# Kernel optimization log

Measured on AMD Instinct MI355X. Metric: run time of the kernel, lower is better.

The kernel has to match this reference:

```python
import math
import jax, jax.numpy as jnp
from jax import lax
import numpy as np

D_MODEL = 2048
BATCH = 4
SEQ = 4096
DEPTH = 4

HEAD_DIM = 128
BR_WIDTH = 1024
N_BRANCH = 3
ROPE_THETA = 500000.0
ROPE_DIM = HEAD_DIM // 4
Q_BLOCK = 128
EPS = 1e-6
NEG_INF = -1e30
FORCE_SCORE = 1e6

DIFF_HEADS = BR_WIDTH // (2 * HEAD_DIM)
DIFF_NORM_EPS = 1e-5
NSA_HEADS = BR_WIDTH // HEAD_DIM
NSA_GROUPS = 2
NSA_REP = NSA_HEADS // NSA_GROUPS
CMP_LEN = 32
CMP_STRIDE = 16
SLC_LEN = 64
SLC_TOPK = 16
WINDOW = 512
SLC_Q_CHUNK = 64
SB_HEADS = BR_WIDTH // HEAD_DIM

NSA_KV = NSA_GROUPS * HEAD_DIM
IN_SPLITS = (
    2 * DIFF_HEADS * HEAD_DIM, 2 * DIFF_HEADS * HEAD_DIM, BR_WIDTH, BR_WIDTH,
    BR_WIDTH, NSA_KV, NSA_KV, NSA_KV, NSA_KV, NSA_KV, NSA_KV, 3 * NSA_HEADS, BR_WIDTH,
    BR_WIDTH, BR_WIDTH, BR_WIDTH, BR_WIDTH,
    N_BRANCH * D_MODEL,
)
N_IN = sum(IN_SPLITS)


def rmsnorm(x, g, eps=EPS):
    xf = x.astype(jnp.float32)
    y = xf * lax.rsqrt(jnp.mean(xf * xf, axis=-1, keepdims=True) + eps)
    return (y * g.astype(jnp.float32)).astype(x.dtype)


def rope_tables(S):
    pos = jnp.arange(S, dtype=jnp.float32)
    inv = ROPE_THETA ** (-jnp.arange(0, ROPE_DIM, 2, dtype=jnp.float32) / ROPE_DIM)
    ang = pos[:, None] * inv[None, :]
    return jnp.cos(ang), jnp.sin(ang)


def partial_rope(x, cos, sin):
    half = ROPE_DIM // 2
    shape = (1, x.shape[1]) + (1,) * (x.ndim - 3) + (half,)
    cs = cos.reshape(shape).astype(x.dtype)
    sn = sin.reshape(shape).astype(x.dtype)
    x1, x2, xp = x[..., :half], x[..., half:ROPE_DIM], x[..., ROPE_DIM:]
    return jnp.concatenate([x1 * cs - x2 * sn, x2 * cs + x1 * sn, xp], axis=-1)


def diff_attention(q, k, v, lq1, lk1, lq2, lk2, norm_g, layer_idx):
    B, S, H = q.shape[0], q.shape[1], q.shape[2]
    nb = S // Q_BLOCK
    lam_init = 0.8 - 0.6 * math.exp(-0.3 * layer_idx)
    f32 = jnp.float32
    lam = (jnp.exp(jnp.sum(lq1.astype(f32) * lk1.astype(f32)))
           - jnp.exp(jnp.sum(lq2.astype(f32) * lk2.astype(f32))) + lam_init)
    scale = HEAD_DIM ** -0.5
    kpos = jnp.arange(S)
    qb = q.reshape(B, nb, Q_BLOCK, H, 2, HEAD_DIM).transpose(1, 0, 2, 3, 4, 5)

    def block(args):
        qblk, b = args
        s = jnp.einsum('bqhcd,bkhcd->bhcqk', qblk, k).astype(f32) * scale
        qpos = b * Q_BLOCK + jnp.arange(Q_BLOCK)
        s = jnp.where(kpos[None, :] <= qpos[:, None], s, NEG_INF)
        p = jax.nn.softmax(s, axis=-1)
        a = p[:, :, 0] - lam * p[:, :, 1]
        return jnp.einsum('bhqk,bkhe->bqhe', a.astype(v.dtype), v)

    o = lax.map(block, (qb, jnp.arange(nb)))
    o = o.transpose(1, 0, 2, 3, 4).reshape(B, S, H, 2 * HEAD_DIM)
    o = rmsnorm(o, norm_g, eps=DIFF_NORM_EPS) * (1.0 - lam_init)
    return o.reshape(B, S, H * 2 * HEAD_DIM)


def stick_breaking(q, k, v):
    B, S, H = q.shape[0], q.shape[1], q.shape[2]
    nb = S // Q_BLOCK
    scale = HEAD_DIM ** -0.5
    kpos = jnp.arange(S)
    qb = q.reshape(B, nb, Q_BLOCK, H, HEAD_DIM).transpose(1, 0, 2, 3, 4)

    def block(args):
        qblk, b = args
        z = jnp.einsum('bqhd,bkhd->bhqk', qblk, k).astype(jnp.float32) * scale
        qpos = b * Q_BLOCK + jnp.arange(Q_BLOCK)
        strict = kpos[None, :] < qpos[:, None]
        log_1m = jnp.where(strict, jax.nn.log_sigmoid(-z), 0.0)
        after = lax.cumsum(log_1m, axis=3, reverse=True) - log_1m
        a = jnp.where(strict, jnp.exp(jax.nn.log_sigmoid(z) + after), 0.0)
        return jnp.einsum('bhqk,bkhd->bqhd', a.astype(v.dtype), v)

    o = lax.map(block, (qb, jnp.arange(nb)))
    return o.transpose(1, 0, 2, 3, 4).reshape(B, S, H * HEAD_DIM)


def compress(x, pe, w1, w2):
    B, S, G, d = x.shape
    n_cmp = (S - CMP_LEN) // CMP_STRIDE + 1
    idx = CMP_STRIDE * jnp.arange(n_cmp)[:, None] + jnp.arange(CMP_LEN)[None, :]
    blk = x[:, idx] + pe[None, None, :, None, :]
    flat = blk.transpose(0, 1, 3, 2, 4).reshape(B, n_cmp, G, CMP_LEN * d)
    return jax.nn.silu(flat @ w1) @ w2


def nsa_attention(q, kc, vc, ks, vs, kw, vw, gate_logits, pe_k, w1_k, w2_k, pe_v, w1_v, w2_v):
    B, S = q.shape[0], q.shape[1]
    G, R, d = NSA_GROUPS, NSA_REP, HEAD_DIM
    f32 = jnp.float32
    scale = d ** -0.5
    qg = q.reshape(B, S, G, R, d)
    t = jnp.arange(S)

    kcmp = compress(kc, pe_k, w1_k, w2_k)
    vcmp = compress(vc, pe_v, w1_v, w2_v)
    n_cmp = kcmp.shape[1]
    cend = CMP_STRIDE * jnp.arange(n_cmp) + CMP_LEN - 1
    cvalid = cend[None, :] <= t[:, None]
    s = jnp.einsum('btgrd,bngd->bgrtn', qg, kcmp).astype(f32) * scale
    p_cmp = jnp.where(cvalid, jax.nn.softmax(jnp.where(cvalid, s, NEG_INF), axis=-1), 0.0)
    o_cmp = jnp.einsum('bgrtn,bngd->btgrd', p_cmp.astype(vcmp.dtype), vcmp)

    n_slc = S // SLC_LEN
    cstart = CMP_STRIDE * jnp.arange(n_cmp)
    sstart = SLC_LEN * jnp.arange(n_slc)
    overlap = ((cstart[:, None] < sstart[None, :] + SLC_LEN)
               & (cstart[:, None] + CMP_LEN > sstart[None, :])).astype(f32)
    imp = jnp.einsum('bgrtn,nj->bgtj', p_cmp, overlap)
    jj = jnp.arange(n_slc)
    tblk = t // SLC_LEN
    forced = (jj[None, :] == tblk[:, None]) | (jj[None, :] == 0)
    imp = jnp.where(forced, FORCE_SCORE, imp)
    imp = jnp.where(jj[None, :] <= tblk[:, None], imp, NEG_INF)
    n_sel = min(SLC_TOPK, n_slc)
    top_val, top_idx = lax.top_k(imp, n_sel)
    sel_ok = top_val > 0.5 * NEG_INF

    ks_blk = ks.reshape(B, n_slc, SLC_LEN, G, d).transpose(0, 3, 1, 2, 4)
    vs_blk = vs.reshape(B, n_slc, SLC_LEN, G, d).transpose(0, 3, 1, 2, 4)
    C = SLC_Q_CHUNK
    nc = S // C
    q_ch = qg.reshape(B, nc, C, G, R, d).transpose(1, 0, 3, 4, 2, 5)
    i_ch = top_idx.reshape(B, G, nc, C, n_sel).transpose(2, 0, 1, 3, 4)
    ok_ch = sel_ok.reshape(B, G, nc, C, n_sel).transpose(2, 0, 1, 3, 4)
    bi = jnp.arange(B)[:, None, None, None]
    gi = jnp.arange(G)[None, :, None, None]

    def sel_block(args):
        qc, ic, okc, cb = args
        kg = ks_blk[bi, gi, ic]
        vg = vs_blk[bi, gi, ic]
        sc = jnp.einsum('bgrcd,bgcnld->bgrcnl', qc, kg).astype(f32) * scale
        tpos = cb * C + jnp.arange(C)
        kpos = ic[..., None] * SLC_LEN + jnp.arange(SLC_LEN)
        ok = okc[..., None] & (kpos <= tpos[None, None, :, None, None])
        sc = jnp.where(ok[:, :, None], sc, NEG_INF)
        p = jax.nn.softmax(sc.reshape(B, G, R, C, n_sel * SLC_LEN), axis=-1)
        p = p.reshape(B, G, R, C, n_sel, SLC_LEN)
        return jnp.einsum('bgrcnl,bgcnld->bgrcd', p.astype(vg.dtype), vg)

    o_slc = lax.map(sel_block, (q_ch, i_ch, ok_ch, jnp.arange(nc)))
    o_slc = o_slc.transpose(1, 0, 4, 2, 3, 5).reshape(B, S, G, R, d)

    nb = S // Q_BLOCK
    span = WINDOW + Q_BLOCK
    kp = jnp.pad(kw, ((0, 0), (WINDOW, 0), (0, 0), (0, 0)))
    vp = jnp.pad(vw, ((0, 0), (WINDOW, 0), (0, 0), (0, 0)))
    widx = Q_BLOCK * jnp.arange(nb)[:, None] + jnp.arange(span)[None, :]
    kb, vb = kp[:, widx], vp[:, widx]
    qb = qg.reshape(B, nb, Q_BLOCK, G, R, d)
    sw = jnp.einsum('bnqgrd,bnkgd->bgrnqk', qb, kb).astype(f32) * scale
    tpos = Q_BLOCK * jnp.arange(nb)[:, None] + jnp.arange(Q_BLOCK)[None, :]
    kpos = (widx - WINDOW)[:, None, :]
    wok = (kpos <= tpos[:, :, None]) & (kpos > tpos[:, :, None] - WINDOW) & (kpos >= 0)
    pw = jax.nn.softmax(jnp.where(wok, sw, NEG_INF), axis=-1)
    o_win = jnp.einsum('bgrnqk,bnkgd->bnqgrd', pw.astype(vb.dtype), vb).reshape(B, S, G, R, d)

    g = jax.nn.sigmoid(gate_logits.reshape(B, S, G, R, 3))
    o = g[..., 0:1] * o_cmp + g[..., 1:2] * o_slc + g[..., 2:3] * o_win
    return o.reshape(B, S, NSA_HEADS * d)


def setup_inputs(seed: int = 0) -> dict:
    key = jax.random.key(seed)
    ks = jax.random.split(key, 20)
    f32 = jnp.float32

    def nrm(k, shape, s):
        return jax.random.normal(k, shape, f32) * s

    D = D_MODEL
    return {
        "x": nrm(ks[0], (BATCH, SEQ, D), 1.0),
        "c": nrm(ks[1], (BATCH, D), 1.0),
        "norm_pre_g": 1.0 + nrm(ks[2], (DEPTH, D), 0.05),
        "norm_post_g": 1.0 + nrm(ks[3], (DEPTH, D), 0.05),
        "w_ada": nrm(ks[4], (DEPTH, D, 3 * D), 0.5 * D ** -0.5),
        "b_ada": nrm(ks[5], (DEPTH, 3 * D), 0.01),
        "w_in": nrm(ks[6], (DEPTH, D, N_IN), D ** -0.5),
        "lambda_q1": nrm(ks[7], (DEPTH, HEAD_DIM), 0.1),
        "lambda_k1": nrm(ks[8], (DEPTH, HEAD_DIM), 0.1),
        "lambda_q2": nrm(ks[9], (DEPTH, HEAD_DIM), 0.1),
        "lambda_k2": nrm(ks[10], (DEPTH, HEAD_DIM), 0.1),
        "diff_norm_g": 1.0 + nrm(ks[11], (DEPTH, 2 * HEAD_DIM), 0.05),
        "cmp_pe_k": nrm(ks[12], (DEPTH, CMP_LEN, HEAD_DIM), 0.02),
        "cmp_w1_k": nrm(ks[13], (DEPTH, CMP_LEN * HEAD_DIM, HEAD_DIM), (CMP_LEN * HEAD_DIM) ** -0.5),
        "cmp_w2_k": nrm(ks[14], (DEPTH, HEAD_DIM, HEAD_DIM), HEAD_DIM ** -0.5),
        "cmp_pe_v": nrm(ks[15], (DEPTH, CMP_LEN, HEAD_DIM), 0.02),
        "cmp_w1_v": nrm(ks[16], (DEPTH, CMP_LEN * HEAD_DIM, HEAD_DIM), (CMP_LEN * HEAD_DIM) ** -0.5),
        "cmp_w2_v": nrm(ks[17], (DEPTH, HEAD_DIM, HEAD_DIM), HEAD_DIM ** -0.5),
        "w_branch": nrm(ks[18], (DEPTH, N_BRANCH, BR_WIDTH, D), BR_WIDTH ** -0.5),
        "w_out": nrm(ks[19], (DEPTH, D, D), D ** -0.5),
    }


def reference(x, c, norm_pre_g, norm_post_g, w_ada, b_ada, w_in, lambda_q1, lambda_k1,
              lambda_q2, lambda_k2, diff_norm_g, cmp_pe_k, cmp_w1_k, cmp_w2_k,
              cmp_pe_v, cmp_w1_v, cmp_w2_v, w_branch, w_out):
    B, S, D = x.shape
    cos, sin = rope_tables(S)
    split_points = [int(v) for v in np.cumsum(IN_SPLITS)[:-1]]
    for l in range(DEPTH):
        mod = jax.nn.silu(c) @ w_ada[l] + b_ada[l]
        shift, scale, gate = jnp.split(mod, 3, axis=-1)
        h = rmsnorm(x, norm_pre_g[l]) * (1.0 + scale[:, None, :]) + shift[:, None, :]
        (a_q, a_k, a_v, a_z,
         n_q, n_kc, n_vc, n_ks, n_vs, n_kw, n_vw, n_g, n_z,
         sb_q, sb_k, sb_v, sb_z, m_g) = jnp.split(h @ w_in[l], split_points, axis=-1)

        a_q = partial_rope(a_q.reshape(B, S, DIFF_HEADS, 2, HEAD_DIM), cos, sin)
# ... rest of the reference not shown
```

## Files before the change

### kernel.hip

```cpp
#include <hip/hip_runtime.h>
#include <cstdio>
#include <cstdint>

#ifndef MK_ONE_LAUNCH
#define MK_ONE_LAUNCH 1
#endif
#ifndef PROBE_DUP_MASK
#define PROBE_DUP_MASK 0
#endif

namespace pg8 {
#define PG8_LAS __attribute__((address_space(3)))
typedef unsigned short bf16_t;
typedef short bf16x8 __attribute__((ext_vector_type(8)));
typedef float f32x4 __attribute__((ext_vector_type(4)));
typedef unsigned u32x4 __attribute__((ext_vector_type(4)));
constexpr int BM = 256, BK = 64, HALF = 128, HTB = HALF * BK * 2  , STAGE_BYTES = 8 * HTB, NXCD = 8, WGM = 8;

__host__ __device__ __forceinline__ int lds_byte(int r, int c) { const int st = (r >> 4) * 2 + (c >> 5), rr = r & 15, cc = c & 31, ob = rr * 64 + cc * 2; return st * 1024 + (ob ^ (((ob >> 9) & 1) << 5)); }
__host__ __device__ __forceinline__ void stage_rc(int b, int& R, int& C) { const int st = b / 1024, sb = b % 1024, swz = sb ^ (((sb >> 9) & 1) << 5); R = (st >> 1) * 16 + swz / 64; C = (st & 1) * 32 + (swz % 64) / 2; }
__host__ __device__ __forceinline__ int perm32(int rho) { const int n = rho >> 4, i = rho & 15; return 8 * (i >> 2) + 4 * n + (i & 3); }

struct Unit { int pm, pn; };
struct Gemm { const bf16_t* A; const bf16_t* Bt; int M, N, K; };
// ... 133 lines not shown
    if constexpr (Epi::AFTER_DRAIN) { E.fused(acc, cur, wr, wc, fr, fq, lds, wid, lane); S.done(cur); }
#undef PG8_SA
#undef PG8_SB
#undef PG8_STAGE
#undef PG8_LDA
#undef PG8_LD8
#undef PG8_LDB
#undef PG8_MMA
#undef PG8_WAIT_V
#undef PG8_WAIT_L
#undef PG8_BAR
#undef PG8_SCHED
}
}
#define XB_TMO      128
#define XB_XCNT(j)  (256  + 64 * (j))
#define XB_XSUB(j)  (1280 + 64 * (j))
#define XB_XGEN(j)  (2304 + 64 * (j))
#define XB_TOP      3328
#define XB_TOPGEN   3392
#define XCD_BAR_WORDS 3456
#define XB_SPIN_CAP (1u << 18)
#define LAS __attribute__((address_space(3)))

__device__ __forceinline__ unsigned xb_ld(unsigned* p)              { return __hip_atomic_load(p, __ATOMIC_RELAXED, __HIP_MEMORY_SCOPE_AGENT); }
__device__ __forceinline__ unsigned xb_add(unsigned* p, unsigned v) { return __hip_atomic_fetch_add(p, v, __ATOMIC_RELAXED, __HIP_MEMORY_SCOPE_AGENT); }
__device__ __forceinline__ unsigned xb_xcc_id() { return (unsigned)__builtin_amdgcn_s_getreg((3 << 11) | 20) & 0xFu; }
#define XB_SPIN(cond, bar) do { unsigned _sp = 0; while (cond) { __builtin_amdgcn_s_sleep(1); \
    if ((++_sp & 255u) == 0u) { if (xb_ld(&(bar)[XB_TMO])) break; if (_sp > XB_SPIN_CAP) { atomicAdd(&(bar)[XB_TMO], 1u); break; } } } } while (0)

struct XcdBarrier {
    unsigned* bar; unsigned x;
    volatile LAS unsigned* st;
};

__device__ __forceinline__ XcdBarrier xcd_barrier_post(unsigned* bar, volatile LAS unsigned* st) {
    XcdBarrier b; b.bar = bar; b.x = xb_xcc_id(); b.st = st;
    if (threadIdx.x == 0) (void)xb_add(&bar[XB_XCNT(b.x)], 1u);
    return b;
}
__device__ __forceinline__ void xcd_barrier_complete(unsigned* bar, unsigned x, unsigned& nloc, unsigned& nx) {
    const unsigned G = gridDim.x * gridDim.y * gridDim.z;
    unsigned sum, cnt, mine, sp = 0u;
    for (;;) {
        sum = 0u; cnt = 0u; mine = 0u;
#pragma unroll
        for (unsigned j = 0; j < 16; ++j) { const unsigned c = xb_ld(&bar[XB_XCNT(j)]); sum += c; cnt += (c > 0u) ? 1u : 0u; mine = (j == x) ? c : mine; }
        if (sum == G) break;
        __builtin_amdgcn_s_sleep(1);
        if ((++sp & 255u) == 0u) { if (xb_ld(&bar[XB_TMO])) break; if (sp > XB_SPIN_CAP) { atomicAdd(&bar[XB_TMO], 1u); break; } }
    }
    nloc = mine > 0u ? mine : 1u; nx = cnt > 0u ? cnt : 1u;
}

__device__ __forceinline__ void xcd_barrier(const XcdBarrier& b) {
    asm volatile("s_waitcnt vmcnt(0)" ::: "memory");
    __syncthreads();
    if (threadIdx.x == 0) {
        unsigned* bar = b.bar;
        __builtin_amdgcn_s_waitcnt(0);
        unsigned nloc = b.st[0], nx = b.st[1];
        if (nloc == 0u) { xcd_barrier_complete(bar, b.x, nloc, nx); b.st[0] = nloc; b.st[1] = nx; }
        const unsigned old = xb_add(&bar[XB_XSUB(b.x)], 1u);
        const unsigned gen = old / nloc;
        if (old + 1u == (gen + 1u) * nloc) {
            __builtin_amdgcn_fence(__ATOMIC_RELEASE, "agent");
            asm volatile("s_waitcnt vmcnt(0)" ::: "memory");
            const unsigned og = xb_add(&bar[XB_TOP], 1u);
            const unsigned tg = og / nx;
            if (og + 1u == (tg + 1u) * nx) xb_add(&bar[XB_TOPGEN], 1u);
            else XB_SPIN(xb_ld(&bar[XB_TOPGEN]) == tg, bar);
            __builtin_amdgcn_fence(__ATOMIC_ACQUIRE, "agent");
            xb_add(&bar[XB_XGEN(b.x)], 1u);
            asm volatile("s_waitcnt vmcnt(0)" ::: "memory");
        } else {
            XB_SPIN(xb_ld(&bar[XB_XGEN(b.x)]) == gen, bar);
            __builtin_amdgcn_fence(__ATOMIC_ACQUIRE, "agent");
            asm volatile("s_waitcnt vmcnt(0)" ::: "memory");
        }
    }
    __syncthreads();
}

__device__ __forceinline__ void group_barrier(unsigned* bar, unsigned* ctr, unsigned target) {
    asm volatile("s_waitcnt vmcnt(0)" ::: "memory");
    __syncthreads();
    if (threadIdx.x == 0) {
        __builtin_amdgcn_s_waitcnt(0);
        __builtin_amdgcn_fence(__ATOMIC_RELEASE, "agent");
        asm volatile("s_waitcnt vmcnt(0)" ::: "memory");
        (void)xb_add(ctr, 1u);
        XB_SPIN(xb_ld(ctr) < target, bar);
        __builtin_amdgcn_fence(__ATOMIC_ACQUIRE, "agent");
        asm volatile("s_waitcnt vmcnt(0)" ::: "memory");
    }
    __syncthreads();
}

__device__ __forceinline__ void wg_publish(unsigned* ctr) {
    asm volatile("s_waitcnt vmcnt(0)" ::: "memory");
    __syncthreads();
    if (threadIdx.x == 0) { __builtin_amdgcn_s_waitcnt(0); __builtin_amdgcn_fence(__ATOMIC_RELEASE, "agent"); asm volatile("s_waitcnt vmcnt(0)" ::: "memory"); (void)xb_add(ctr, 1u); }
}
__device__ __forceinline__ void wg_await(unsigned* bar, unsigned* ctr, unsigned target) {
    if (threadIdx.x == 0) { XB_SPIN(xb_ld(ctr) < target, bar); __builtin_amdgcn_fence(__ATOMIC_ACQUIRE, "agent"); asm volatile("s_waitcnt vmcnt(0)" ::: "memory"); }
    __syncthreads();
}

typedef unsigned short bf16;
typedef unsigned long long u64;
constexpr int NBATCH = 4, SEQ = 4096, DM = 2048, MTOK = NBATCH * SEQ, DEPTH = 4;
constexpr int N_IN = 17944, LDP = 18176;
constexpr int C_AQ = 0, C_AK = 1024, C_AV = 2048, C_AZ = 3072;
constexpr int C_NQ = 4096, C_NKC = 5120, C_NVC = 5376, C_NKS = 5632, C_NVS = 5888, C_NKW = 6144, C_NVW = 6400, C_NZ = 6656;
constexpr int C_SQ = 7680, C_SK = 8704, C_SV = 9728, C_SZ = 10752, C_NG = 11776, C_MG = 12032;
constexpr int N_BF = 12032, N_F8 = 6144;
constexpr float F8_SCALE_H = 32.f, F8_SCALE_W = 2048.f, F8_UNSCALE = 1.0f / (32.f * 2048.f);
constexpr u64 ROPE_BLOCKS = 0xFFFFull | (0x3FFull << 32) | (3ull << 44) | (3ull << 48);

constexpr size_t MiB = 1u << 20;
constexpr size_t WS_CTL = 0;
constexpr size_t CTL_BYTES = 1 * MiB;
constexpr size_t WS_ROPE = 1 * MiB;
constexpr size_t WS_MOD = 2 * MiB;
constexpr size_t WS_LAM = 3 * MiB;
constexpr size_t WS_MODP = 4 * MiB;
constexpr size_t WS_KCMP = 20 * MiB;
constexpr size_t WS_VCMP = 21 * MiB;
constexpr size_t WS_SELM = 22 * MiB;
constexpr size_t WS_W1K = 24 * MiB;
constexpr size_t WS_W1V = 28 * MiB;
constexpr size_t WS_W2K = 32 * MiB;
constexpr size_t WS_W2V = 33 * MiB;
constexpr size_t WS_WOUT = 34 * MiB;
constexpr size_t WS_WBR = 66 * MiB;
constexpr size_t WS_WIN = 114 * MiB;
constexpr size_t WS_H = 398 * MiB;
constexpr size_t WS_PROJ = 462 * MiB;
constexpr size_t WS_DIFFO = 1030 * MiB;
constexpr size_t WS_YS = 1094 * MiB;
constexpr size_t WS_OWIN = 1190 * MiB;
constexpr size_t WS_OCMP = 1222 * MiB;
constexpr size_t WS_WG8 = 1254 * MiB;
constexpr size_t WS_H8 = 1302 * MiB;
constexpr size_t WS_MERGED = 1382 * MiB;
constexpr size_t WS_OUTPRE = 1446 * MiB;
constexpr size_t WS_END = 1510 * MiB;

constexpr int CW_TMO = 0;
constexpr int CW_QUEUE = 8192;
constexpr int CW_CMPD = 5632, CW_DIFFD = 6144;
constexpr int CW_GRP = 5120;
constexpr int CW_BAR = 1024;

constexpr int LDS_MAIN = 131072;
constexpr int LDS_AUX = 131072;
constexpr int LDS_CTL = 147456;
constexpr int LDS_BYTES = 147712;

#define GAS __attribute__((address_space(1)))
typedef float f32x2 __attribute__((ext_vector_type(2)));
typedef unsigned u32x2 __attribute__((ext_vector_type(2)));
__device__ __forceinline__ float bf2f(unsigned short b) { return __uint_as_float(((unsigned)b) << 16); }
__device__ __forceinline__ unsigned f2bf(float f) { unsigned u = __float_as_uint(f); return (u + 0x7fffu + ((u >> 16) & 1u)) >> 16; }
__device__ __forceinline__ unsigned pk2(float lo, float hi) { unsigned r; asm volatile("v_cvt_pk_bf16_f32 %0, %1, %2" : "=v"(r) : "v"(lo), "v"(hi)); return r; }
__device__ __forceinline__ float clamp8(float x) { return fminf(fmaxf(x, -448.f), 448.f); }
__device__ __forceinline__ unsigned pk4_fp8(float a, float b, float c, float d) {
    int w = __builtin_amdgcn_cvt_pk_fp8_f32(clamp8(a), clamp8(b), 0, false); w = __builtin_amdgcn_cvt_pk_fp8_f32(clamp8(c), clamp8(d), w, true); return (unsigned)w; }
__device__ __forceinline__ float lo_bf(unsigned w) { return __uint_as_float(w << 16); }
__device__ __forceinline__ float hi_bf(unsigned w) { return __uint_as_float(w & 0xffff0000u); }
__device__ __forceinline__ float sigmoidf_(float x) { return __builtin_amdgcn_rcpf(1.0f + __builtin_amdgcn_exp2f(-1.4426950408889634f * x)); }
__device__ __forceinline__ float siluf_(float x) { return x * sigmoidf_(x); }
__device__ __forceinline__ float other_half(float x) {
    auto rr = __builtin_amdgcn_permlane32_swap(__float_as_uint(x), __float_as_uint(x), false, false);
    return __uint_as_float((__lane_id() & 32) ? rr[0] : rr[1]);
}

__device__ __forceinline__ int opaque_tid() { const int w = __builtin_amdgcn_readfirstlane((int)threadIdx.x >> 6);
    int t = w * 64 + (int)__builtin_amdgcn_mbcnt_hi(~0u, __builtin_amdgcn_mbcnt_lo(~0u, 0u)); asm volatile("" : "+v"(t)); return t; }
struct Params {
    const float* x; const float* c; const float* norm_pre_g; const float* norm_post_g; const float* w_ada; const float* b_ada; const float* w_in;
    const float* lq1; const float* lk1; const float* lq2; const float* lk2; const float* diff_norm_g;
    const float* pe_k; const float* w1_k; const float* w2_k; const float* pe_v; const float* w1_v; const float* w2_v; const float* w_branch; const float* w_out;
    float* out; unsigned char* ws;
};

namespace pg8 {
struct EpiProj {
    static constexpr bool PERM = true, AFTER_DRAIN = false;
    bf16_t* __restrict__ O; const float* __restrict__ rope;
    __device__ __forceinline__ void operator()(const f32x4 (&acc)[2][2][4][2], const Unit& u, int wr, int wc, int fr, int fq) const {
        run(acc, u, wr, wc, fr, fq); if constexpr (((PROBE_DUP_MASK) >> 15) & 1) { asm volatile("" ::: "memory"); run(acc, u, wr, wc, fr, fq); } }
    __device__ __forceinline__ void run(const f32x4 (&acc)[2][2][4][2], const Unit& u, int wr, int wc, int fr, int fq) const {
        const int row0 = u.pm * BM + wr * 64 + fr, col0 = u.pn * BM + wc * 32 + 8 * fq;
        const bool rot = wc == 0 && u.pn < 32 && ((ROPE_BLOCKS >> (2 * u.pn)) & 1ull);
        const float sg = (fq < 2) ? -1.f : 1.f;
#pragma unroll
        for (int ai = 0; ai < 2; ++ai) {
            f32x4 c0[4], c1[4], s0[4], s1[4];
            if (rot) {
#pragma unroll
                for (int m = 0; m < 4; ++m) { const float* cs = rope + (size_t)((row0 + ai * HALF + m * 16) & (SEQ - 1)) * 32 + 8 * (fq & 1);
                    c0[m] = *(const f32x4*)cs; c1[m] = *(const f32x4*)(cs + 4); s0[m] = *(const f32x4*)(cs + 16); s1[m] = *(const f32x4*)(cs + 20); }
                asm volatile("" ::: "memory");
            }
#pragma unroll
            for (int m = 0; m < 4; ++m) {
                const int row = row0 + ai * HALF + m * 16;
                bf16_t* rowp = O + (size_t)row * LDP + col0;
#pragma unroll
                for (int bj = 0; bj < 2; ++bj) {
                    f32x4 v0 = acc[ai][bj][m][0], v1 = acc[ai][bj][m][1];
                    if (rot) {
                        f32x4 o0, o1;
#pragma unroll
                        for (int j = 0; j < 4; ++j) { o0[j] = other_half(v0[j]); o1[j] = other_half(v1[j]); }
                        v0 = v0 * c0[m] + sg * (o0 * s0[m]); v1 = v1 * c1[m] + sg * (o1 * s1[m]);
                    }
                    u32x4 w; w.x = cvt_pk_bf16(v0[0], v0[1]); w.y = cvt_pk_bf16(v0[2], v0[3]); w.z = cvt_pk_bf16(v1[0], v1[1]); w.w = cvt_pk_bf16(v1[2], v1[3]);
                    *(u32x4*)(rowp + bj * HALF) = w;
                }
            }
        }
    }
};
struct EpiPlain {
    static constexpr bool PERM = true, AFTER_DRAIN = false;
    bf16_t* O; int ldc;
    __device__ __forceinline__ void operator()(const f32x4 (&acc)[2][2][4][2], const Unit& u, int wr, int wc, int fr, int fq) const {
        const int row0 = u.pm * BM + wr * 64 + fr, col0 = u.pn * BM + wc * 32 + 8 * fq;
#pragma unroll
        for (int ai = 0; ai < 2; ++ai)
#pragma unroll
            for (int m = 0; m < 4; ++m) {
// ... 1065 lines not shown
    t -= 3 * CT_WBR1; if (t < CT_WOUT1) return conv_wout(P, l, t);
    return conv_win(P, l + 1, t - CT_WOUT1); }
__device__ __forceinline__ void conv_item(const Params& P, int l, int item, char* lds) {
    const int nt_ = (l + 1 < DEPTH) ? CT_DEF : CT_DEF_A, t0 = item * CONV_TPI, t1 = (t0 + CONV_TPI < nt_) ? t0 + CONV_TPI : nt_;
    f32x4 r[8]; ConvTile c = conv_decode_def(P, l, t0); conv_tile_load(r, c.src, c.lds_, c.nvalid);
    for (int t = t0; t < t1; ++t) {
        ConvTile cn = c; f32x4 rn[8];
        if (t + 1 < t1) { cn = conv_decode_def(P, l, t + 1); conv_tile_load(rn, cn.src, cn.lds_, cn.nvalid); }
        conv_tile_store(r, c.dst, c.ldd, lds, c.dst8);
        if (t + 1 < t1) {
#pragma unroll
            for (int i = 0; i < 8; ++i) r[i] = rn[i]; }
        c = cn;
    }
}
__device__ __forceinline__ void prologue_phase(const Params& P, char* lds) {
    const int tid = opaque_tid();
    {
        f32x4 r[8]; int t = blockIdx.x;
        ConvTile c = {}; if (t < CT_PRO) { c = conv_decode_pro(P, t); conv_tile_load(r, c.src, c.lds_, c.nvalid); }
        while (t < CT_PRO) {
            const int tn = t + gridDim.x; ConvTile cn = c; f32x4 rn[8];
            if (tn < CT_PRO) { cn = conv_decode_pro(P, tn); conv_tile_load(rn, cn.src, cn.lds_, cn.nvalid); }
            conv_tile_store(r, c.dst, c.ldd, lds, c.dst8);
            if (tn < CT_PRO) {
#pragma unroll
                for (int i = 0; i < 8; ++i) r[i] = rn[i]; }
            c = cn; t = tn;
        }
    }
    {
        float* sl = (float*)lds;
        float* modp = (float*)(P.ws + WS_MODP);
        for (int it = blockIdx.x; it < 4 * 32 * 12; it += gridDim.x) {
            const int l = it / 384, r = it % 384, kc = r / 12, jb = r % 12, j = jb * 512 + tid;
            __syncthreads();
            if (tid < 256) { const int b = tid >> 6, k = tid & 63; sl[tid] = siluf_(P.c[(size_t)b * DM + kc * 64 + k]); }
            __syncthreads();
            const float* w = P.w_ada + ((size_t)l * DM + kc * 64) * 6144 + j;
            float a0 = 0.f, a1 = 0.f, a2 = 0.f, a3 = 0.f;
#pragma unroll 16
            for (int k = 0; k < 64; ++k) { const float wv = w[(size_t)k * 6144]; a0 += sl[k] * wv; a1 += sl[64 + k] * wv; a2 += sl[128 + k] * wv; a3 += sl[192 + k] * wv; }
            float* mp = modp + (((size_t)l * 32 + kc) * 4) * 6144 + j;
            mp[0] = a0; mp[6144] = a1; mp[2 * 6144] = a2; mp[3 * 6144] = a3;
        }
        __syncthreads();
    }
    {
        float* rope = (float*)(P.ws + WS_ROPE);
        for (int i = blockIdx.x * 512 + tid; i < SEQ * 16; i += gridDim.x * 512) {
            const int pos = i >> 4, fi = i & 15;
            const float inv = powf(500000.0f, -(float)(2 * fi) / 32.0f);
            const float ang = (float)pos * inv;
            rope[pos * 32 + fi] = cosf(ang); rope[pos * 32 + 16 + fi] = sinf(ang);
        }
    }
}
__device__ __forceinline__ void modreduce_phase(const Params& P) {
    const int tid = opaque_tid();
    const float* modp = (const float*)(P.ws + WS_MODP); float* mod = (float*)(P.ws + WS_MOD);
    for (int i = blockIdx.x * 512 + tid; i < 4 * 4 * 6144; i += gridDim.x * 512) {
        const int l = i / (4 * 6144), r = i % (4 * 6144), b = r / 6144, j = r % 6144;
        float s = P.b_ada[(size_t)l * 6144 + j];
        for (int kc = 0; kc < 32; ++kc) s += modp[(((size_t)l * 32 + kc) * 4 + b) * 6144 + j];
        mod[i] = s;
    }
    if (blockIdx.x == 0 && tid < 256) {
        const int l = tid >> 6, lane = tid & 63;
        float s1 = P.lq1[l * 128 + lane] * P.lk1[l * 128 + lane] + P.lq1[l * 128 + 64 + lane] * P.lk1[l * 128 + 64 + lane];
        float s2 = P.lq2[l * 128 + lane] * P.lk2[l * 128 + lane] + P.lq2[l * 128 + 64 + lane] * P.lk2[l * 128 + 64 + lane];
        s1 = wave_sum(s1); s2 = wave_sum(s2);
        if (lane == 0) ((float*)(P.ws + WS_LAM))[l] = expf(s1) - expf(s2) + (0.8f - 0.6f * expf(-0.3f * (float)l));
    }
}

__device__ __forceinline__ BlockRef diff_ref(const bf16* proj, int item, int pass) {
    const int bh = item >> 3, x = item & 7, b = bh >> 4, hh = bh & 15, h = hh >> 2, c = (hh >> 1) & 1, vh = hh & 1;
    const int qb = pass ? 15 - x : x;
    BlockRef r; const bf16* base = proj + (size_t)b * SEQ * LDP;
    r.Q = base + (size_t)qb * QB * LDP + C_AQ + (h * 2 + c) * 128; r.K = base + C_AK + (h * 2 + c) * 128; r.V = base + C_AV + h * 256 + vh * 128;
    r.M = nullptr; r.P0 = qb * QB; r.row0 = b * SEQ + qb * QB + c * MTOK; r.aux = h * 256 + vh * 128; r.aux2 = 0; return r;
}
__device__ __forceinline__ BlockRef win_ref(const bf16* proj, int item, int pass) {
    const int bg = item >> 5, x = item & 31, qb = pass ? 63 - x : x, b = bg >> 1, g = bg & 1, head = g * 4;
    BlockRef r; const bf16* base = proj + (size_t)b * SEQ * LDP;
    r.Q = base + (size_t)qb * 64 * LDP + C_NQ + head * 128; r.K = base + C_NKW + g * 128; r.V = base + C_NVW + g * 128;
    r.M = nullptr; r.P0 = qb * 64; r.row0 = b * SEQ + qb * 64; r.aux = head * 128; r.aux2 = head; return r;
}
__device__ __forceinline__ BlockRef slc_ref(const bf16* proj, const u64* selm, int item, int pass) {
    const int bg = item >> 5, x = item & 31, b = bg >> 1, g = bg & 1, head = g * 4;
    const int qb = pass ? 63 - x : x;
    BlockRef r; const bf16* base = proj + (size_t)b * SEQ * LDP;
    r.Q = base + (size_t)qb * 64 * LDP + C_NQ + head * 128; r.K = base + C_NKS + g * 128; r.V = base + C_NVS + g * 128;
    r.M = selm + (size_t)(b * 2 + g) * SEQ; r.P0 = qb * 64; r.row0 = b * SEQ + qb * 64; r.aux = head * 128; r.aux2 = head; return r;
}
__device__ __forceinline__ BlockRef sb_ref(const bf16* proj, int blk) {
    const int bh = blk >> 4, qb = blk & 15, b = bh >> 3, head = bh & 7;
    BlockRef r; const bf16* base = proj + (size_t)b * SEQ * LDP;
    r.Q = base + (size_t)qb * QB * LDP + C_SQ + head * 128; r.K = base + C_SK + head * 128; r.V = base + C_SV + head * 128;
    r.M = nullptr; r.P0 = qb * QB; r.row0 = b * SEQ + qb * QB; r.aux = head * 128; r.aux2 = head; return r;
}

constexpr int N_PHASES = 3 + 7 * DEPTH;
typedef const __attribute__((address_space(4))) Params* kparams_t;
__device__ __forceinline__ kparams_t kparams() { kparams_t p = (kparams_t)__builtin_amdgcn_kernarg_segment_ptr(); asm volatile("" : "+s"(p)); return p; }
__device__ __forceinline__ Params load_params(kparams_t k) { Params p;
    p.x = k->x; p.c = k->c; p.norm_pre_g = k->norm_pre_g; p.norm_post_g = k->norm_post_g; p.w_ada = k->w_ada; p.b_ada = k->b_ada; p.w_in = k->w_in;
    p.lq1 = k->lq1; p.lk1 = k->lk1; p.lq2 = k->lq2; p.lk2 = k->lk2; p.diff_norm_g = k->diff_norm_g;
    p.pe_k = k->pe_k; p.w1_k = k->w1_k; p.w2_k = k->w2_k; p.pe_v = k->pe_v; p.w1_v = k->w1_v; p.w2_v = k->w2_v; p.w_branch = k->w_branch; p.w_out = k->w_out;
    p.out = k->out; p.ws = k->ws; return p; }
template <int MODE> __global__ void __launch_bounds__(512, 2) hybrid_fwd(Params Parg, int ph_lo, int ph_hi) {
    extern __shared__ __attribute__((aligned(16))) unsigned char lds_raw[];
    char* lds = (char*)lds_raw;
    (void)Parg;
    { const int tid = threadIdx.x;
      if (tid < 64) ((volatile unsigned*)(lds + LDS_CTL))[tid] = 0u; }
    __syncthreads();
    const bool one = (ph_hi - ph_lo) > 1;
    if (one) (void)xcd_barrier_post((unsigned*)(kparams()->ws + WS_CTL) + CW_BAR, (volatile LAS unsigned*)(lds + LDS_CTL));
#define IN(k) (ph_lo <= (k) && (k) < ph_hi)
#define TY(t) (MODE < 0 || MODE == (t) || ((t) == 4 && MODE >= 10 && MODE < 14))
#define SUB(s_) (MODE < 10 || MODE == 10 + (s_))
#define SEAM(k) do { if ((k) + 1 < ph_hi) { XcdBarrier b_; b_.bar = (unsigned*)(kparams()->ws + WS_CTL) + CW_BAR; b_.x = xb_xcc_id(); b_.st = (volatile LAS unsigned*)(lds + LDS_CTL); xcd_barrier(b_); } } while (0)
#define LOCAL_SEAM(k) do { if ((k) + 1 < ph_hi) { asm volatile("s_waitcnt vmcnt(0)" ::: "memory"); __syncthreads(); \
        if (threadIdx.x == 0) { __builtin_amdgcn_fence(__ATOMIC_ACQUIRE, "agent"); asm volatile("s_waitcnt vmcnt(0)" ::: "memory"); } __syncthreads(); } } while (0)
#define GROUP_SEAM(k, use_) do { if ((k) + 1 < ph_hi) { if (grp_ok) { unsigned* ctl_ = (unsigned*)(kparams()->ws + WS_CTL); group_barrier(ctl_ + CW_BAR, ctl_ + CW_GRP + 64 * (blockIdx.x & 7), 32u * (unsigned)(use_)); } else SEAM(k); } } while (0)
#define REP(id) for (int rep_ = 0; rep_ < ((((PROBE_DUP_MASK) >> (id)) & 1) ? 2 : 1); ++rep_)
#define KP() const Params P = load_params(kparams()); bf16* proj = (bf16*)(P.ws + WS_PROJ); const int G = gridDim.x, c = blockIdx.x; (void)proj; (void)G; (void)c
    if constexpr (TY(0)) if (IN(0)) { { KP(); REP(0) prologue_phase(P, lds); } SEAM(0); }
    if constexpr (TY(1)) if (IN(1)) { { KP(); REP(1) modreduce_phase(P); } SEAM(1); }
    if constexpr (TY(2)) if (IN(2)) { { KP(); REP(2) norm_phase(P, 0, P.x); } SEAM(2); }

    const bool grp_ok = gridDim.x == 256;
    for (int l = 0; l < DEPTH; ++l) {
        const int pb = 3 + 7 * l;
        if constexpr (TY(3)) if (IN(pb + 0)) {
            { KP();
            pg8::Gemm g{(const pg8::bf16_t*)(P.ws + WS_H), (const pg8::bf16_t*)(P.ws + WS_WIN) + (size_t)l * LDP * DM, MTOK, N_BF, DM};
            pg8::StaticOrder S; S.init(MTOK, N_BF, G, c);
            pg8::EpiProj E{(pg8::bf16_t*)proj, (const float*)(P.ws + WS_ROPE)};
            REP(3) pg8::gemm_phase<pg8::EpiProj, pg8::StaticOrder, true, true>((PG8_LAS unsigned char*)lds_raw, g, S, E);
            pg8::Gemm g8{(const pg8::bf16_t*)(P.ws + WS_H8), (const pg8::bf16_t*)(P.ws + WS_WG8 + (size_t)l * N_F8 * DM), MTOK, N_F8, DM / 2};
            pg8::StaticOrder S8; S8.init(MTOK, N_F8, G, c);
            pg8::EpiGate8 E8{(pg8::bf16_t*)proj};
            REP(3) pg8::gemm_phase<pg8::EpiGate8, pg8::StaticOrder, false, true, true>((PG8_LAS unsigned char*)lds_raw, g8, S8, E8); }
            SEAM(pb + 0);
        }
        if constexpr (TY(4)) if (IN(pb + 1)) {
            if constexpr (SUB(0)) REP(10) {
                KP();
                for (int L = c; L < 256; L += G) {
                    const int bhc = L >> 3, x = L & 7, b = bhc >> 3, h = (bhc >> 1) & 3, cm = bhc & 1;
                    const bf16* base = proj + (size_t)b * SEQ * LDP;
                    for (int pass = 0; pass < 2; ++pass) {
                        const int qb = pass ? 15 - x : x;
                        BlockRef r; r.Q = base + (size_t)qb * QB * LDP + C_AQ + (h * 2 + cm) * 128; r.K = base + C_AK + (h * 2 + cm) * 128; r.V = base + C_AV + h * 256;
                        r.M = nullptr; r.P0 = qb * QB; r.row0 = b * SEQ + qb * QB + cm * MTOK; r.aux = h * 256; r.aux2 = 0;
                        diff_block(r, (bf16*)(P.ws + WS_DIFFO), lds);
                    }
                    wg_publish((unsigned*)(P.ws + WS_CTL) + CW_DIFFD);
                }
            }
            if constexpr (SUB(1)) REP(11) {
                KP();
                EpiAttnStore E{(bf16*)(P.ws + WS_OWIN), 1024, lds};
                for (int L0 = c; L0 < 256; L0 += G) { const int L = L0;
                    for (int pass = 0; pass < 2; ++pass) { const BlockRef cur = win_ref(proj, L, pass); attn_simple<false, 512, 4, EpiAttnStore>(cur, lds, E); } }
            }
            if constexpr (SUB(2)) {
                KP();
                EpiSb E{proj, (bf16*)(P.ws + WS_YS) + (size_t)2 * MTOK * 1024, lds};
                unsigned* qctr = (unsigned*)(P.ws + WS_CTL) + CW_QUEUE + 64 * l;
                volatile unsigned* qslot = (volatile unsigned*)(lds + LDS_CTL + 64);
                const bool t0 = threadIdx.x == 0;
                if (t0) *qslot = __hip_atomic_fetch_add(qctr, 1u, __ATOMIC_RELAXED, __HIP_MEMORY_SCOPE_AGENT);
                __syncthreads(); unsigned it = *qslot; __syncthreads();
                const unsigned nq = 640u + (unsigned)conv_def_items(l);
                while (it < nq) {
                    unsigned nx = 0u; if (t0) nx = __hip_atomic_fetch_add(qctr, 1u, __ATOMIC_RELAXED, __HIP_MEMORY_SCOPE_AGENT);
                    if (it < 128u) { const int kv = (int)it >> 6, bg = ((int)it >> 3) & 7, nt = (int)it & 7;
                        compress_item(proj, (kv ? P.pe_v : P.pe_k) + (size_t)l * 32 * 128, (const bf16*)(P.ws + (kv ? WS_W1V : WS_W1K)) + (size_t)l * 128 * 4096,
                                      (const bf16*)(P.ws + (kv ? WS_W2V : WS_W2K)) + (size_t)l * 128 * 128, (bf16*)(P.ws + (kv ? WS_VCMP : WS_KCMP)), kv, bg, nt, lds);
                        wg_publish((unsigned*)(P.ws + WS_CTL) + CW_CMPD + 64 * bg); }
                    else if (it >= 640u) conv_item(P, l, (int)it - 640, lds);
                    else { const int idx = (int)it - 128, b = idx >> 7, hp = (idx >> 5) & 3, qh = 31 - (idx & 31);
                        const bf16* base = proj + (size_t)b * SEQ * LDP + hp * 256;
                        SbPairRef pr; pr.Q = base + (size_t)qh * 128 * LDP + C_SQ; pr.K = base + C_SK; pr.V = base + C_SV; pr.P0 = qh * 128; pr.row0 = b * SEQ + qh * 128; pr.aux = hp * 256;
                        sb_pair(pr, lds, E); }
                    if (t0) *qslot = nx;
                    __syncthreads(); it = *qslot; __syncthreads();
                }
            }
            LOCAL_SEAM(pb + 1);
        }
        if constexpr (TY(5)) if (IN(pb + 2)) {
            { KP(); REP(5) for (int it = c; it < 256; it += G) {
                unsigned* ctl_ = (unsigned*)(P.ws + WS_CTL); wg_await(ctl_ + CW_BAR, ctl_ + CW_CMPD + 64 * (it >> 5), 16u * (unsigned)(l + 1));
                cmp_pair(proj, (const bf16*)(P.ws + WS_KCMP), (const bf16*)(P.ws + WS_VCMP), (bf16*)(P.ws + WS_OCMP), (u64*)(P.ws + WS_SELM), it, lds); } }
            LOCAL_SEAM(pb + 2);
        }
        if constexpr (TY(6)) if (IN(pb + 3)) {
            { KP();
            EpiNsaCombine E{proj, (const bf16*)(P.ws + WS_OCMP), (const bf16*)(P.ws + WS_OWIN), (bf16*)(P.ws + WS_YS) + (size_t)MTOK * 1024, lds};
            const u64* selm = (const u64*)(P.ws + WS_SELM);
            REP(6) { for (int L = c; L < 256; L += G) {
                for (int pass = 0; pass < 2; ++pass) { const BlockRef cur = slc_ref(proj, selm, L, pass); attn_simple<true, 1 << 30, 4, EpiNsaCombine>(cur, lds, E); }
            } } }
            { KP(); unsigned* ctl_ = (unsigned*)(P.ws + WS_CTL); wg_await(ctl_ + CW_BAR, ctl_ + CW_DIFFD, 256u * (unsigned)(l + 1));
              REP(14) diffpost_phase(P, l); }
            SEAM(pb + 3);
        }
        if constexpr (TY(7)) if (IN(pb + 4)) {
            { KP();
            pg8::Gemm g{(const pg8::bf16_t*)(P.ws + WS_YS), (const pg8::bf16_t*)(P.ws + WS_WBR) + (size_t)l * 3 * DM * 1024, 3 * MTOK, 3 * DM, 1024};
            pg8::BranchOrder S{G, c};
            pg8::EpiBranch E{(const pg8::bf16_t*)proj, (pg8::bf16_t*)(P.ws + WS_MERGED)};
            REP(7) pg8::gemm_phase<pg8::EpiBranch, pg8::BranchOrder, false, true>((PG8_LAS unsigned char*)lds_raw, g, S, E); }
            GROUP_SEAM(pb + 4, 3 * l + 1);
        }
        if constexpr (TY(8)) if (IN(pb + 5)) {
            { KP();
            pg8::Gemm g{(const pg8::bf16_t*)(P.ws + WS_MERGED), (const pg8::bf16_t*)(P.ws + WS_WOUT) + (size_t)l * DM * DM, MTOK, DM, DM};
            pg8::StaticOrder S; S.init(MTOK, DM, G, c);
            pg8::EpiPlain E{(pg8::bf16_t*)(P.ws + WS_OUTPRE), DM};
            REP(8) pg8::gemm_phase<pg8::EpiPlain, pg8::StaticOrder, false, true>((PG8_LAS unsigned char*)lds_raw, g, S, E); }
            GROUP_SEAM(pb + 5, 3 * l + 2);
        }
        if constexpr (TY(9)) if (IN(pb + 6)) {
            { KP(); post_phase(P, l, l == 0 ? P.x : P.out, grp_ok); }
            GROUP_SEAM(pb + 6, 3 * l + 3);
        }
    }
#undef IN
#undef TY
#undef SUB
#undef SEAM
#undef REP
#undef KP
}

#if MK_ONE_LAUNCH
static hipError_t set_attrs() { return hipFuncSetAttribute((const void*)hybrid_fwd<-1>, hipFuncAttributeMaxDynamicSharedMemorySize, LDS_BYTES); }
#else
template <int T> static hipError_t set_attr1() { return hipFuncSetAttribute((const void*)hybrid_fwd<T>, hipFuncAttributeMaxDynamicSharedMemorySize, LDS_BYTES); }
static hipError_t set_attrs() { hipError_t e = hipSuccess, r;
    r = set_attr1<0>(); if (r != hipSuccess) e = r; r = set_attr1<1>(); if (r != hipSuccess) e = r; r = set_attr1<2>(); if (r != hipSuccess) e = r; r = set_attr1<3>(); if (r != hipSuccess) e = r;
    r = set_attr1<5>(); if (r != hipSuccess) e = r; r = set_attr1<6>(); if (r != hipSuccess) e = r; r = set_attr1<7>(); if (r != hipSuccess) e = r;
    r = set_attr1<8>(); if (r != hipSuccess) e = r; r = set_attr1<9>(); if (r != hipSuccess) e = r;
    r = set_attr1<10>(); if (r != hipSuccess) e = r; r = set_attr1<11>(); if (r != hipSuccess) e = r; r = set_attr1<12>(); if (r != hipSuccess) e = r; r = set_attr1<13>(); if (r != hipSuccess) e = r; return e; }
static void launch_phase(int ty, int grid, hipStream_t stream, const Params& p, int k) {
    switch (ty) {
    case 0: hipLaunchKernelGGL(hybrid_fwd<0>, dim3(grid), dim3(512), LDS_BYTES, stream, p, k, k + 1); break;
    case 1: hipLaunchKernelGGL(hybrid_fwd<1>, dim3(grid), dim3(512), LDS_BYTES, stream, p, k, k + 1); break;
    case 2: hipLaunchKernelGGL(hybrid_fwd<2>, dim3(grid), dim3(512), LDS_BYTES, stream, p, k, k + 1); break;
    case 3: hipLaunchKernelGGL(hybrid_fwd<3>, dim3(grid), dim3(512), LDS_BYTES, stream, p, k, k + 1); break;
    case 4: hipLaunchKernelGGL(hybrid_fwd<10>, dim3(grid), dim3(512), LDS_BYTES, stream, p, k, k + 1);
            hipLaunchKernelGGL(hybrid_fwd<11>, dim3(grid), dim3(512), LDS_BYTES, stream, p, k, k + 1);
            hipLaunchKernelGGL(hybrid_fwd<12>, dim3(grid), dim3(512), LDS_BYTES, stream, p, k, k + 1);
            hipLaunchKernelGGL(hybrid_fwd<13>, dim3(grid), dim3(512), LDS_BYTES, stream, p, k, k + 1); break;
    case 5: hipLaunchKernelGGL(hybrid_fwd<5>, dim3(grid), dim3(512), LDS_BYTES, stream, p, k, k + 1); break;
    case 6: hipLaunchKernelGGL(hybrid_fwd<6>, dim3(grid), dim3(512), LDS_BYTES, stream, p, k, k + 1); break;
    case 7: hipLaunchKernelGGL(hybrid_fwd<7>, dim3(grid), dim3(512), LDS_BYTES, stream, p, k, k + 1); break;
    case 8: hipLaunchKernelGGL(hybrid_fwd<8>, dim3(grid), dim3(512), LDS_BYTES, stream, p, k, k + 1); break;
    default: hipLaunchKernelGGL(hybrid_fwd<9>, dim3(grid), dim3(512), LDS_BYTES, stream, p, k, k + 1); break;
    }
}
#endif
extern "C" void kernel_launch(void* const* d_in, const int* in_sizes, int n_in, void* d_out, int out_size, void* d_ws, size_t ws_size, hipStream_t stream) {
    static int grid = 0;
    if (grid == 0) {
        if (n_in != 20 || out_size != MTOK * DM || ws_size < WS_END) { fprintf(stderr, "kernel_launch: unexpected shapes (n_in %d, out %d, ws %zu < %zu)\n", n_in, out_size, ws_size, (size_t)WS_END); grid = -1; return; }
        int dev = 0, cus = 0, per_cu = 0;
        if (hipGetDevice(&dev) != hipSuccess || hipDeviceGetAttribute(&cus, hipDeviceAttributeMultiprocessorCount, dev) != hipSuccess) { grid = -1; return; }
        if (set_attrs() != hipSuccess) { fprintf(stderr, "kernel_launch: hipFuncSetAttribute failed\n"); grid = -1; return; }
        (void)per_cu;
        (void)hipGetLastError();
        grid = cus;
    }
    if (grid < 0) return;
    (void)hipMemsetAsync((char*)d_ws + WS_CTL, 0, CTL_BYTES, stream);
    Params p{};
    p.x = (const float*)d_in[0]; p.c = (const float*)d_in[1]; p.norm_pre_g = (const float*)d_in[2]; p.norm_post_g = (const float*)d_in[3];
    p.w_ada = (const float*)d_in[4]; p.b_ada = (const float*)d_in[5]; p.w_in = (const float*)d_in[6];
    p.lq1 = (const float*)d_in[7]; p.lk1 = (const float*)d_in[8]; p.lq2 = (const float*)d_in[9]; p.lk2 = (const float*)d_in[10]; p.diff_norm_g = (const float*)d_in[11];
    p.pe_k = (const float*)d_in[12]; p.w1_k = (const float*)d_in[13]; p.w2_k = (const float*)d_in[14]; p.pe_v = (const float*)d_in[15]; p.w1_v = (const float*)d_in[16]; p.w2_v = (const float*)d_in[17];
    p.w_branch = (const float*)d_in[18]; p.w_out = (const float*)d_in[19];
    p.out = (float*)d_out; p.ws = (unsigned char*)d_ws;
#if MK_ONE_LAUNCH
    hipLaunchKernelGGL(hybrid_fwd<-1>, dim3(grid), dim3(512), LDS_BYTES, stream, p, 0, N_PHASES);
#else
    for (int k = 0; k < N_PHASES; ++k) launch_phase(k < 3 ? k : 3 + (k - 3) % 7, grid, stream, p, k);
#endif
// ... 2 lines not shown
```

Baseline: 8.330 ms.

## Replace fine-grained publish/await counters with a full barrier and relocate diffpost

Removes the per-workgroup publish/await counters that let compressed-attention and diff-post work start as soon as their producers finished. A full XCD barrier now sits after the compress/stick-breaking queue, and diffpost_phase moves into the cmp_pair phase. The group barrier also skips its release fence when every participating block is on a single XCD, detected through a per-group XCD bitmask. The window-attention item mapping changes to pair adjacent q-blocks rather than mirrored ones. This cuts counter traffic and fence cost, but gives up dataflow overlap and loses the load balancing the mirrored pairing provided.

```diff
diff --git a/kernel.hip b/kernel.hip
--- a/kernel.hip
+++ b/kernel.hip
@@ -239,28 +239,19 @@
     __syncthreads();
 }
 
-__device__ __forceinline__ void group_barrier(unsigned* bar, unsigned* ctr, unsigned target) {
+__device__ __forceinline__ void group_barrier(unsigned* bar, unsigned* ctr, unsigned target, unsigned* xmask, volatile LAS unsigned* st) {
     asm volatile("s_waitcnt vmcnt(0)" ::: "memory");
     __syncthreads();
     if (threadIdx.x == 0) {
         __builtin_amdgcn_s_waitcnt(0);
-        __builtin_amdgcn_fence(__ATOMIC_RELEASE, "agent");
-        asm volatile("s_waitcnt vmcnt(0)" ::: "memory");
+        unsigned mode = st[5];
+        if (mode == 0u) { mode = (__popc(xb_ld(xmask)) == 1) ? 1u : 2u; st[5] = mode; }
+        if (mode != 1u) { __builtin_amdgcn_fence(__ATOMIC_RELEASE, "agent"); asm volatile("s_waitcnt vmcnt(0)" ::: "memory"); }
         (void)xb_add(ctr, 1u);
         XB_SPIN(xb_ld(ctr) < target, bar);
         __builtin_amdgcn_fence(__ATOMIC_ACQUIRE, "agent");
         asm volatile("s_waitcnt vmcnt(0)" ::: "memory");
     }
-    __syncthreads();
-}
-
-__device__ __forceinline__ void wg_publish(unsigned* ctr) {
-    asm volatile("s_waitcnt vmcnt(0)" ::: "memory");
-    __syncthreads();
-    if (threadIdx.x == 0) { __builtin_amdgcn_s_waitcnt(0); __builtin_amdgcn_fence(__ATOMIC_RELEASE, "agent"); asm volatile("s_waitcnt vmcnt(0)" ::: "memory"); (void)xb_add(ctr, 1u); }
-}
-__device__ __forceinline__ void wg_await(unsigned* bar, unsigned* ctr, unsigned target) {
-    if (threadIdx.x == 0) { XB_SPIN(xb_ld(ctr) < target, bar); __builtin_amdgcn_fence(__ATOMIC_ACQUIRE, "agent"); asm volatile("s_waitcnt vmcnt(0)" ::: "memory"); }
     __syncthreads();
 }
 
@@ -306,7 +297,7 @@
 
 constexpr int CW_TMO = 0;
 constexpr int CW_QUEUE = 8192;
-constexpr int CW_CMPD = 5632, CW_DIFFD = 6144;
+constexpr int CW_GXM = 5632;
 constexpr int CW_GRP = 5120;
 constexpr int CW_BAR = 1024;
 
@@ -1538,7 +1529,7 @@
     r.M = nullptr; r.P0 = qb * QB; r.row0 = b * SEQ + qb * QB + c * MTOK; r.aux = h * 256 + vh * 128; r.aux2 = 0; return r;
 }
 __device__ __forceinline__ BlockRef win_ref(const bf16* proj, int item, int pass) {
-    const int bg = item >> 5, x = item & 31, qb = pass ? 63 - x : x, b = bg >> 1, g = bg & 1, head = g * 4;
+    const int blk = item * 2 + pass, bg = blk >> 6, qb = blk & 63, b = bg >> 1, g = bg & 1, head = g * 4;
     BlockRef r; const bf16* base = proj + (size_t)b * SEQ * LDP;
     r.Q = base + (size_t)qb * 64 * LDP + C_NQ + head * 128; r.K = base + C_NKW + g * 128; r.V = base + C_NVW + g * 128;
     r.M = nullptr; r.P0 = qb * 64; r.row0 = b * SEQ + qb * 64; r.aux = head * 128; r.aux2 = head; return r;
@@ -1574,13 +1565,14 @@
     __syncthreads();
     const bool one = (ph_hi - ph_lo) > 1;
     if (one) (void)xcd_barrier_post((unsigned*)(kparams()->ws + WS_CTL) + CW_BAR, (volatile LAS unsigned*)(lds + LDS_CTL));
+    if (one && threadIdx.x == 0) (void)__hip_atomic_fetch_or((unsigned*)(kparams()->ws + WS_CTL) + CW_GXM + 64 * (blockIdx.x & 7), 1u << xb_xcc_id(), __ATOMIC_RELAXED, __HIP_MEMORY_SCOPE_AGENT);
 #define IN(k) (ph_lo <= (k) && (k) < ph_hi)
 #define TY(t) (MODE < 0 || MODE == (t) || ((t) == 4 && MODE >= 10 && MODE < 14))
 #define SUB(s_) (MODE < 10 || MODE == 10 + (s_))
 #define SEAM(k) do { if ((k) + 1 < ph_hi) { XcdBarrier b_; b_.bar = (unsigned*)(kparams()->ws + WS_CTL) + CW_BAR; b_.x = xb_xcc_id(); b_.st = (volatile LAS unsigned*)(lds + LDS_CTL); xcd_barrier(b_); } } while (0)
 #define LOCAL_SEAM(k) do { if ((k) + 1 < ph_hi) { asm volatile("s_waitcnt vmcnt(0)" ::: "memory"); __syncthreads(); \
         if (threadIdx.x == 0) { __builtin_amdgcn_fence(__ATOMIC_ACQUIRE, "agent"); asm volatile("s_waitcnt vmcnt(0)" ::: "memory"); } __syncthreads(); } } while (0)
-#define GROUP_SEAM(k, use_) do { if ((k) + 1 < ph_hi) { if (grp_ok) { unsigned* ctl_ = (unsigned*)(kparams()->ws + WS_CTL); group_barrier(ctl_ + CW_BAR, ctl_ + CW_GRP + 64 * (blockIdx.x & 7), 32u * (unsigned)(use_)); } else SEAM(k); } } while (0)
+#define GROUP_SEAM(k, use_) do { if ((k) + 1 < ph_hi) { if (grp_ok) { unsigned* ctl_ = (unsigned*)(kparams()->ws + WS_CTL); group_barrier(ctl_ + CW_BAR, ctl_ + CW_GRP + 64 * (blockIdx.x & 7), 32u * (unsigned)(use_), ctl_ + CW_GXM + 64 * (blockIdx.x & 7), (volatile LAS unsigned*)(lds + LDS_CTL)); } else SEAM(k); } } while (0)
 #define REP(id) for (int rep_ = 0; rep_ < ((((PROBE_DUP_MASK) >> (id)) & 1) ? 2 : 1); ++rep_)
 #define KP() const Params P = load_params(kparams()); bf16* proj = (bf16*)(P.ws + WS_PROJ); const int G = gridDim.x, c = blockIdx.x; (void)proj; (void)G; (void)c
     if constexpr (TY(0)) if (IN(0)) { { KP(); REP(0) prologue_phase(P, lds); } SEAM(0); }
@@ -1614,7 +1606,6 @@
                         r.M = nullptr; r.P0 = qb * QB; r.row0 = b * SEQ + qb * QB + cm * MTOK; r.aux = h * 256; r.aux2 = 0;
                         diff_block(r, (bf16*)(P.ws + WS_DIFFO), lds);
                     }
-                    wg_publish((unsigned*)(P.ws + WS_CTL) + CW_DIFFD);
                 }
             }
             if constexpr (SUB(1)) REP(11) {
@@ -1636,8 +1627,7 @@
                     unsigned nx = 0u; if (t0) nx = __hip_atomic_fetch_add(qctr, 1u, __ATOMIC_RELAXED, __HIP_MEMORY_SCOPE_AGENT);
                     if (it < 128u) { const int kv = (int)it >> 6, bg = ((int)it >> 3) & 7, nt = (int)it & 7;
                         compress_item(proj, (kv ? P.pe_v : P.pe_k) + (size_t)l * 32 * 128, (const bf16*)(P.ws + (kv ? WS_W1V : WS_W1K)) + (size_t)l * 128 * 4096,
-                                      (const bf16*)(P.ws + (kv ? WS_W2V : WS_W2K)) + (size_t)l * 128 * 128, (bf16*)(P.ws + (kv ? WS_VCMP : WS_KCMP)), kv, bg, nt, lds);
-                        wg_publish((unsigned*)(P.ws + WS_CTL) + CW_CMPD + 64 * bg); }
+                                      (const bf16*)(P.ws + (kv ? WS_W2V : WS_W2K)) + (size_t)l * 128 * 128, (bf16*)(P.ws + (kv ? WS_VCMP : WS_KCMP)), kv, bg, nt, lds); }
                     else if (it >= 640u) conv_item(P, l, (int)it - 640, lds);
                     else { const int idx = (int)it - 128, b = idx >> 7, hp = (idx >> 5) & 3, qh = 31 - (idx & 31);
                         const bf16* base = proj + (size_t)b * SEQ * LDP + hp * 256;
@@ -1647,12 +1637,12 @@
                     __syncthreads(); it = *qslot; __syncthreads();
                 }
             }
-            LOCAL_SEAM(pb + 1);
+            SEAM(pb + 1);
         }
         if constexpr (TY(5)) if (IN(pb + 2)) {
-            { KP(); REP(5) for (int it = c; it < 256; it += G) {
-                unsigned* ctl_ = (unsigned*)(P.ws + WS_CTL); wg_await(ctl_ + CW_BAR, ctl_ + CW_CMPD + 64 * (it >> 5), 16u * (unsigned)(l + 1));
-                cmp_pair(proj, (const bf16*)(P.ws + WS_KCMP), (const bf16*)(P.ws + WS_VCMP), (bf16*)(P.ws + WS_OCMP), (u64*)(P.ws + WS_SELM), it, lds); } }
+            { KP(); REP(5) for (int it = c; it < 256; it += G)
+                cmp_pair(proj, (const bf16*)(P.ws + WS_KCMP), (const bf16*)(P.ws + WS_VCMP), (bf16*)(P.ws + WS_OCMP), (u64*)(P.ws + WS_SELM), it, lds);
+            REP(14) diffpost_phase(P, l); }
             LOCAL_SEAM(pb + 2);
         }
         if constexpr (TY(6)) if (IN(pb + 3)) {
@@ -1662,8 +1652,6 @@
             REP(6) { for (int L = c; L < 256; L += G) {
                 for (int pass = 0; pass < 2; ++pass) { const BlockRef cur = slc_ref(proj, selm, L, pass); attn_simple<true, 1 << 30, 4, EpiNsaCombine>(cur, lds, E); }
             } } }
-            { KP(); unsigned* ctl_ = (unsigned*)(P.ws + WS_CTL); wg_await(ctl_ + CW_BAR, ctl_ + CW_DIFFD, 256u * (unsigned)(l + 1));
-              REP(14) diffpost_phase(P, l); }
             SEAM(pb + 3);
         }
         if constexpr (TY(7)) if (IN(pb + 4)) {
```

After: 8.254 ms. No clear change (-0.9%).
